# Kernel optimization log

Measured on AMD Instinct MI355X. Metric: run time of the kernel, lower is better.

The kernel has to match this reference:

```python
"""Two-layer hybrid decoder trunk (causal), all SEQ positions at once.

Layer 0 (even): RMSNorm -> ONE combined input projection whose columns are
partitioned between two parallel head groups:
  A: chunked gMLP spatial gating (16 channel groups, causal 128x128 position
     mixing inside each 128-position chunk), widened by a SiLU gate path,
  B: Mamba-2 SSD (32 heads x 64, 4 B/C groups, state 128, causal depthwise
     conv on x/B/C, chunked scan, SiLU-gated grouped RMSNorm),
  branch outputs concatenated -> ONE output projection -> residual add.
Layer 1 (odd): RMSNorm -> one projection to q1/q2, k1/k2, v and a SiLU gate ->
  differential attention (16 heads, ALiBi on both softmax maps, learned lambda,
  per-head RMSNorm * (1 - lambda_init)) -> gate -> output projection -> residual.
Final RMSNorm.

Input x: (BATCH, SEQ, D_MODEL) float32. Output: (BATCH, SEQ, D_MODEL).
"""
import math
import jax, jax.numpy as jnp
from jax import lax

D_MODEL = 2048
BATCH = 8
SEQ = 2048
DEPTH = 2

CHUNK = 128
NORM_EPS = 1e-5

GMLP_WIDTH = D_MODEL
GMLP_GROUPS = 16
GMLP_GROUP_DIM = GMLP_WIDTH // GMLP_GROUPS
SSD_WIDTH = D_MODEL
SSD_HEAD_DIM = 64
SSD_HEADS = SSD_WIDTH // SSD_HEAD_DIM
SSD_GROUPS = 4
SSD_STATE = 128
SSD_CONV = 4
SSD_BC_DIM = SSD_GROUPS * SSD_STATE
SSD_CONV_DIM = SSD_WIDTH + 2 * SSD_BC_DIM
EVEN_MIX = GMLP_WIDTH + SSD_WIDTH
EVEN_SPLITS = (2 * GMLP_WIDTH,
               3 * GMLP_WIDTH,
               3 * GMLP_WIDTH + SSD_WIDTH,
               3 * GMLP_WIDTH + SSD_WIDTH + SSD_CONV_DIM)
EVEN_IN = EVEN_SPLITS[-1] + SSD_HEADS

DIFF_HEADS = 16
DIFF_HEAD_DIM = 64
DIFF_V_DIM = 2 * DIFF_HEAD_DIM
DIFF_WIDTH = DIFF_HEADS * DIFF_V_DIM
ODD_IN = 4 * DIFF_WIDTH


def rms_norm(x, g):
    xf = x.astype(jnp.float32)
    y = xf * lax.rsqrt(jnp.mean(xf * xf, axis=-1, keepdims=True) + NORM_EPS)
    return (y * g.astype(jnp.float32)).astype(x.dtype)


def layer_norm(x, g, b):
    xf = x.astype(jnp.float32)
    mu = jnp.mean(xf, axis=-1, keepdims=True)
    var = jnp.mean(jnp.square(xf - mu), axis=-1, keepdims=True)
    y = (xf - mu) * lax.rsqrt(var + NORM_EPS)
    return (y * g.astype(jnp.float32) + b.astype(jnp.float32)).astype(x.dtype)


def gated_group_rms_norm(y, z, g, n_groups):
    yz = y.astype(jnp.float32) * jax.nn.silu(z.astype(jnp.float32))
    shp = yz.shape
    yz = yz.reshape(shp[:-1] + (n_groups, shp[-1] // n_groups))
    yz = yz * lax.rsqrt(jnp.mean(yz * yz, axis=-1, keepdims=True) + NORM_EPS)
    return (yz.reshape(shp) * g.astype(jnp.float32)).astype(z.dtype)


def causal_depthwise_conv(x, w, bias):
    k = w.shape[0]
    out = lax.conv_general_dilated(
        x, w[:, None, :].astype(x.dtype), window_strides=(1,),
        padding=((k - 1, 0),), dimension_numbers=('NWC', 'WIO', 'NWC'),
        feature_group_count=x.shape[-1])
    return out + bias.astype(x.dtype)


def ssd_chunked_scan(x, dt, a, bmat, cmat):
    """Mamba-2 SSD. x: (b,L,H,P); dt: (b,L,H) f32; a: (H,) f32 (negative);
    bmat, cmat: (b,L,G,N). Head h uses group h // (H // G). Returns (b,L,H,P) f32."""
    b, L, H, P = x.shape
    G, N = bmat.shape[2], bmat.shape[3]
    R = H // G
    nc = L // CHUNK
    xdt = (x.astype(jnp.float32) * dt[..., None]).reshape(b, nc, CHUNK, G, R, P)
    adt = (dt * a).reshape(b, nc, CHUNK, G, R)
    a_cum = jnp.cumsum(adt, axis=2)
    bm = bmat.astype(jnp.float32).reshape(b, nc, CHUNK, G, N)
    cm = cmat.astype(jnp.float32).reshape(b, nc, CHUNK, G, N)
    causal = jnp.tril(jnp.ones((CHUNK, CHUNK), dtype=bool))
    seg = a_cum[:, :, :, None] - a_cum[:, :, None, :]
    decay = jnp.exp(jnp.where(causal[None, None, :, :, None, None], seg, -jnp.inf))
    cb = jnp.einsum('bclgn,bcsgn->bclsg', cm, bm)
    y_diag = jnp.einsum('bclsg,bclsgr,bcsgrp->bclgrp', cb, decay, xdt)
    decay_to_end = jnp.exp(a_cum[:, :, -1:] - a_cum)
    states = jnp.einsum('bclgn,bclgr,bclgrp->bcgrpn', bm, decay_to_end, xdt)
    chunk_decay = jnp.exp(a_cum[:, :, -1])

    def step(carry, inp):
        st, dec = inp
        return carry * dec[..., None, None] + st, carry

    init = jnp.zeros((b, G, R, P, N), jnp.float32)
    _, prev = lax.scan(step, init, (jnp.moveaxis(states, 1, 0), jnp.moveaxis(chunk_decay, 1, 0)))
    prev = jnp.moveaxis(prev, 0, 1)
    y_off = jnp.einsum('bclgn,bcgrpn,bclgr->bclgrp', cm, prev, jnp.exp(a_cum))
    return (y_diag + y_off).reshape(b, L, H, P)


def even_layer(x, norm_g, w_in, gmlp_ln_g, gmlp_ln_b, spatial_w, spatial_b,
               conv_w, conv_b, dt_bias, a_log, d_skip, ssm_norm_g, w_out):
    b, L, _ = x.shape
    h = rms_norm(x, norm_g)
    proj = h @ w_in.astype(h.dtype)
    uv, z_a, z_b, xbc, dt_raw = jnp.split(proj, list(EVEN_SPLITS), axis=-1)

    u, v = jnp.split(jax.nn.gelu(uv), 2, axis=-1)
    v = layer_norm(v, gmlp_ln_g, gmlp_ln_b)
    nc = L // CHUNK
    v = v.reshape(b, nc, CHUNK, GMLP_GROUPS, GMLP_GROUP_DIM)
    causal = jnp.tril(jnp.ones((CHUNK, CHUNK), dtype=bool))
    w_s = jnp.where(causal[None], spatial_w, 0).astype(v.dtype)
    v_mix = jnp.einsum('gts,bnsgc->bntgc', w_s, v) + spatial_b.T.astype(v.dtype)[None, None, :, :, None]
    y_a = u * v_mix.reshape(b, L, GMLP_WIDTH) * jax.nn.silu(z_a)

    xbc = jax.nn.silu(causal_depthwise_conv(xbc, conv_w, conv_b))
    xs, bmat, cmat = jnp.split(xbc, [SSD_WIDTH, SSD_WIDTH + SSD_BC_DIM], axis=-1)
    xs = xs.reshape(b, L, SSD_HEADS, SSD_HEAD_DIM)
    bmat = bmat.reshape(b, L, SSD_GROUPS, SSD_STATE)
    cmat = cmat.reshape(b, L, SSD_GROUPS, SSD_STATE)
    dt = jax.nn.softplus(dt_raw.astype(jnp.float32) + dt_bias.astype(jnp.float32))
    a = -jnp.exp(a_log.astype(jnp.float32))
    y = ssd_chunked_scan(xs, dt, a, bmat, cmat) + d_skip.astype(jnp.float32)[:, None] * xs.astype(jnp.float32)
    y_b = gated_group_rms_norm(y.reshape(b, L, SSD_WIDTH), z_b, ssm_norm_g, SSD_GROUPS)

    y_cat = jnp.concatenate([y_a, y_b.astype(y_a.dtype)], axis=-1)
    return x + (y_cat @ w_out.astype(y_cat.dtype)).astype(x.dtype)


def odd_layer(x, norm_g, w_in, lambda_q1, lambda_k1, lambda_q2, lambda_k2,
              subln_g, w_out, layer_idx):
    b, L, _ = x.shape
    h = rms_norm(x, norm_g)
    proj = h @ w_in.astype(h.dtype)
    q, k, v, gate = jnp.split(proj, 4, axis=-1)
    q = q.reshape(b, L, DIFF_HEADS, 2, DIFF_HEAD_DIM).transpose(0, 2, 3, 1, 4)
    k = k.reshape(b, L, DIFF_HEADS, 2, DIFF_HEAD_DIM).transpose(0, 2, 3, 1, 4)
    v = v.reshape(b, L, DIFF_HEADS, DIFF_V_DIM).transpose(0, 2, 1, 3)

    lambda_init = 0.8 - 0.6 * math.exp(-0.3 * layer_idx)
    lam = (jnp.exp(jnp.sum(lambda_q1.astype(jnp.float32) * lambda_k1.astype(jnp.float32)))
           - jnp.exp(jnp.sum(lambda_q2.astype(jnp.float32) * lambda_k2.astype(jnp.float32)))
           + lambda_init)
    slopes = 2.0 ** (-8.0 * (jnp.arange(DIFF_HEADS, dtype=jnp.float32) + 1.0) / DIFF_HEADS)
    scale = DIFF_HEAD_DIM ** -0.5

    outs = []
    for i in range(L // CHUNK):
        n_k = (i + 1) * CHUNK
        q_blk = q[:, :, :, i * CHUNK:n_k]
        s = jnp.einsum('bhiqd,bhikd->bhiqk', q_blk, k[:, :, :, :n_k]).astype(jnp.float32) * scale
        q_pos = i * CHUNK + jnp.arange(CHUNK)
        dist = (q_pos[:, None] - jnp.arange(n_k)[None, :]).astype(jnp.float32)
        s = s - slopes[:, None, None, None] * dist
        s = jnp.where(dist >= 0, s, -jnp.inf)
        p = jax.nn.softmax(s, axis=-1)
        attn = p[:, :, 0] - lam * p[:, :, 1]
        outs.append(jnp.einsum('bhqk,bhkv->bhqv', attn.astype(v.dtype), v[:, :, :n_k]))
    o = jnp.concatenate(outs, axis=2)
    o = rms_norm(o, subln_g) * (1.0 - lambda_init)
    o = o.transpose(0, 2, 1, 3).reshape(b, L, DIFF_WIDTH) * jax.nn.silu(gate)
    return x + (o @ w_out.astype(o.dtype)).astype(x.dtype)


def setup_inputs(seed: int = 0) -> dict:
    key = jax.random.key(seed)
    ks = jax.random.split(key, 24)
    f32 = jnp.float32
    nrm = lambda k, shp, s: jax.random.normal(k, shp, f32) * s
    x = jax.random.normal(ks[0], (BATCH, SEQ, D_MODEL), f32)
    causal = jnp.tril(jnp.ones((CHUNK, CHUNK), f32))
    dt = jnp.exp(jax.random.uniform(ks[9], (SSD_HEADS,), f32) * (math.log(0.1) - math.log(0.001)) + math.log(0.001))
    return {
        "x": x,
        "l0_norm_g": 1.0 + nrm(ks[1], (D_MODEL,), 0.02),
        "l0_w_in": nrm(ks[2], (D_MODEL, EVEN_IN), D_MODEL ** -0.5),
        "l0_gmlp_ln_g": 1.0 + nrm(ks[3], (GMLP_WIDTH,), 0.02),
        "l0_gmlp_ln_b": nrm(ks[4], (GMLP_WIDTH,), 0.02),
        "l0_spatial_w": nrm(ks[5], (GMLP_GROUPS, CHUNK, CHUNK), 1.0) * causal * lax.rsqrt(jnp.arange(1, CHUNK + 1, dtype=f32))[:, None],
        "l0_spatial_b": 1.0 + nrm(ks[6], (GMLP_GROUPS, CHUNK), 0.1),
        "l0_conv_w": nrm(ks[7], (SSD_CONV, SSD_CONV_DIM), SSD_CONV ** -0.5),
        "l0_conv_b": nrm(ks[8], (SSD_CONV_DIM,), 0.02),
        "l0_dt_bias": dt + jnp.log(-jnp.expm1(-dt)),
        "l0_a_log": jnp.log(jax.random.uniform(ks[10], (SSD_HEADS,), f32, 1.0, 16.0)),
        "l0_d_skip": 1.0 + nrm(ks[11], (SSD_HEADS,), 0.1),
        "l0_ssm_norm_g": 1.0 + nrm(ks[12], (SSD_WIDTH,), 0.02),
        "l0_w_out": nrm(ks[13], (EVEN_MIX, D_MODEL), EVEN_MIX ** -0.5),
        "l1_norm_g": 1.0 + nrm(ks[14], (D_MODEL,), 0.02),
        "l1_w_in": nrm(ks[15], (D_MODEL, ODD_IN), D_MODEL ** -0.5),
        "l1_lambda_q1": nrm(ks[16], (DIFF_HEAD_DIM,), 0.1),
        "l1_lambda_k1": nrm(ks[17], (DIFF_HEAD_DIM,), 0.1),
        "l1_lambda_q2": nrm(ks[18], (DIFF_HEAD_DIM,), 0.1),
        "l1_lambda_k2": nrm(ks[19], (DIFF_HEAD_DIM,), 0.1),
        "l1_subln_g": 1.0 + nrm(ks[20], (DIFF_V_DIM,), 0.02),
        "l1_w_out": nrm(ks[21], (DIFF_WIDTH, D_MODEL), DIFF_WIDTH ** -0.5),
        "final_norm_g": 1.0 + nrm(ks[22], (D_MODEL,), 0.02),
    }


def reference(x, l0_norm_g, l0_w_in, l0_gmlp_ln_g, l0_gmlp_ln_b, l0_spatial_w,
              l0_spatial_b, l0_conv_w, l0_conv_b, l0_dt_bias, l0_a_log, l0_d_skip,
              l0_ssm_norm_g, l0_w_out, l1_norm_g, l1_w_in, l1_lambda_q1,
              l1_lambda_k1, l1_lambda_q2, l1_lambda_k2, l1_subln_g, l1_w_out,
              final_norm_g):
    for layer in range(DEPTH):
        if layer % 2 == 0:
            x = even_layer(x, l0_norm_g, l0_w_in, l0_gmlp_ln_g, l0_gmlp_ln_b,
                           l0_spatial_w, l0_spatial_b, l0_conv_w, l0_conv_b,
                           l0_dt_bias, l0_a_log, l0_d_skip, l0_ssm_norm_g, l0_w_out)
        else:
            x = odd_layer(x, l1_norm_g, l1_w_in, l1_lambda_q1, l1_lambda_k1,
                          l1_lambda_q2, l1_lambda_k2, l1_subln_g, l1_w_out, layer)
    return rms_norm(x, final_norm_g)
```

## Files before the change

### kernel.hip

```cpp
#include <hip/hip_runtime.h>
#include <hip/hip_cooperative_groups.h>
#include <cstdio>
#include <cstdint>
#include <cmath>
namespace cg = cooperative_groups;
namespace pg8 {
#define PG8_LAS __attribute__((address_space(3)))
typedef unsigned short bf16_t;
typedef short bf16x8 __attribute__((ext_vector_type(8)));
typedef float f32x4 __attribute__((ext_vector_type(4)));
typedef unsigned u32x4 __attribute__((ext_vector_type(4)));
constexpr int BM = 256, BK = 64, HALF = 128, HTB = HALF * BK * 2  , STAGE_BYTES = 8 * HTB, NXCD = 8, WGM = 8;

__host__ __device__ __forceinline__ int lds_byte(int r, int c) { const int st = (r >> 4) * 2 + (c >> 5), rr = r & 15, cc = c & 31, ob = rr * 64 + cc * 2; return st * 1024 + (ob ^ (((ob >> 9) & 1) << 5)); }
__host__ __device__ __forceinline__ void stage_rc(int b, int& R, int& C) { const int st = b / 1024, sb = b % 1024, swz = sb ^ (((sb >> 9) & 1) << 5); R = (st >> 1) * 16 + swz / 64; C = (st & 1) * 32 + (swz % 64) / 2; }
__host__ __device__ __forceinline__ int perm32(int rho) { const int n = rho >> 4, i = rho & 15; return 8 * (i >> 2) + 4 * n + (i & 3); }

struct Unit { int pm, pn; };
struct Gemm { const bf16_t* A; const bf16_t* Bt; int M, N, K; };

struct StaticOrder {
    int nM, nN, nwg, G, c;
    __host__ __device__ void init(int M, int N, int G_, int c_) { nM = M / BM; nN = N / BM; nwg = nM * nN; G = G_; c = c_; }
    __host__ __device__ bool next(int i, Unit& u) const {
// ... 114 lines not shown
    if constexpr (!ALIGN_EPI) { if (wr == 0) PG8_BAR; }
    PG8_BAR;
    if constexpr (Epi::AFTER_DRAIN) { E.fused(acc, cur, wr, wc, fr, fq, lds, wid, lane); S.done(cur); }
#undef PG8_SA
#undef PG8_SB
#undef PG8_STAGE
#undef PG8_LDA
#undef PG8_LDB
#undef PG8_MMA
#undef PG8_WAIT_V
#undef PG8_WAIT_L
#undef PG8_BAR
#undef PG8_SCHED
}
}

#define LAS __attribute__((address_space(3)))
typedef unsigned short bf16;
typedef unsigned u32x4 __attribute__((ext_vector_type(4)));
typedef unsigned u32x2 __attribute__((ext_vector_type(2)));
typedef float f32x4 __attribute__((ext_vector_type(4)));
typedef float f32x16 __attribute__((ext_vector_type(16)));
typedef short bf16x8 __attribute__((ext_vector_type(8)));

constexpr int M = 16384, DM = 2048, SEQ = 2048, NBATCH = 8, NCH = 16;
constexpr int N0P = 11264, N0R = 11296;
constexpr float EPS = 1e-5f;
constexpr float LOG2E = 1.4426950408889634f;
constexpr float QSCALE = 0.125f * LOG2E;
constexpr float LAMBDA_INIT = 0.35550906f;
constexpr size_t MiB = 1u << 20;
constexpr size_t WS_ST0 = 0, WS_ST1 = 128 * 1024, WS_ST2 = 192 * 1024, WS_CD = 256 * 1024, WS_LAM = 300 * 1024;
constexpr size_t WS_DT = 1 * MiB, WS_WSP = 3 * MiB, WS_W0IN = 4 * MiB, WS_W0OUT = 49 * MiB, WS_W1IN = 65 * MiB, WS_W1OUT = 97 * MiB;
constexpr size_t WS_YCAT = 105 * MiB, WS_ZA = 233 * MiB, WS_V = 297 * MiB, WS_H0 = 361 * MiB, WS_XT = 425 * MiB, WS_CN = 489 * MiB, WS_END = 505 * MiB;
constexpr size_t WS_Q = WS_YCAT, WS_K = WS_YCAT + 64 * MiB, WS_X1 = WS_ZA, WS_STATES = WS_V, WS_VT = WS_H0, WS_X1B = WS_H0, WS_O = WS_H0, WS_VV = WS_XT;
constexpr size_t DO_XBC = 0, DO_BN = 96 * MiB, DO_BT = 112 * MiB, DO_PREV = 0, DO_G = 0;
constexpr int LDS_BYTES = 147456;

__device__ __forceinline__ unsigned pk2(float lo, float hi) {
    typedef float f2 __attribute__((ext_vector_type(2))); typedef __bf16 b2 __attribute__((ext_vector_type(2)));
    f2 v = {lo, hi}; b2 b = __builtin_convertvector(v, b2); return __builtin_bit_cast(unsigned, b);
}
__device__ __forceinline__ float bflo(unsigned u) { return __uint_as_float(u << 16); }
__device__ __forceinline__ float bfhi(unsigned u) { return __uint_as_float(u & 0xffff0000u); }
__device__ __forceinline__ void unpack8(u32x4 r, float* f) { f[0] = bflo(r.x); f[1] = bfhi(r.x); f[2] = bflo(r.y); f[3] = bfhi(r.y); f[4] = bflo(r.z); f[5] = bfhi(r.z); f[6] = bflo(r.w); f[7] = bfhi(r.w); }
__device__ __forceinline__ u32x4 pack8(const float* f) { u32x4 o; o.x = pk2(f[0], f[1]); o.y = pk2(f[2], f[3]); o.z = pk2(f[4], f[5]); o.w = pk2(f[6], f[7]); return o; }
__device__ __forceinline__ float fexp2(float x) { return __builtin_amdgcn_exp2f(x); }
__device__ __forceinline__ float gelu_f(float x) { const float z = 1.5957691216057308f * (x + 0.044715f * x * x * x); return x * __builtin_amdgcn_rcpf(1.0f + __expf(-z)); }
__device__ __forceinline__ float silu_f(float x) { return x * __builtin_amdgcn_rcpf(1.0f + __expf(-x)); }
__device__ __forceinline__ int crow(int r, int h) { return (r & 3) + 8 * (r >> 2) + 4 * h; }
__device__ __forceinline__ f32x16 mfma32(bf16x8 a, bf16x8 b, f32x16 c) { return __builtin_amdgcn_mfma_f32_32x32x16_bf16(a, b, c, 0, 0, 0); }
__device__ __forceinline__ bf16x8 ld_frag16(const bf16* p) { return __builtin_bit_cast(bf16x8, *(const u32x4*)p); }
__device__ __forceinline__ bf16x8 ld_frag8x2(const bf16* p) { const u32x2 lo = *(const u32x2*)p, hi = *(const u32x2*)(p + 8); u32x4 v; v.x = lo.x; v.y = lo.y; v.z = hi.x; v.w = hi.y; return __builtin_bit_cast(bf16x8, v); }
__device__ __forceinline__ bf16x8 pack_frag(const f32x16& x, int s) {
    u32x4 v; v.x = pk2(x[8 * s], x[8 * s + 1]); v.y = pk2(x[8 * s + 2], x[8 * s + 3]); v.z = pk2(x[8 * s + 4], x[8 * s + 5]); v.w = pk2(x[8 * s + 6], x[8 * s + 7]); return __builtin_bit_cast(bf16x8, v);
}
__device__ __forceinline__ float wave_sum(float v) {
#pragma unroll
// ... 68 lines not shown
    }
};

__device__ __forceinline__ void dt_tasks(const PT& p, int lane, int wave) {
    if (wave >= 2) return;
    unsigned char* ws = p.ws; const bf16* H0 = (const bf16*)(ws + WS_H0); const bf16* Wdt = (const bf16*)(ws + WS_W0IN) + (size_t)11264 * 2048; float* DT = (float*)(ws + WS_DT);
    const int r32 = lane & 31, h = lane >> 5;
    for (int task = wave * gridDim.x + blockIdx.x; task < 512; task += 2 * gridDim.x) {
        const bf16* ap = Wdt + (size_t)r32 * 2048 + 8 * h; const bf16* bp = H0 + (size_t)(task * 32 + r32) * 2048 + 8 * h;
        f32x16 acc;
#pragma unroll
        for (int i = 0; i < 16; ++i) acc[i] = 0.f;
#pragma unroll 8
        for (int st = 0; st < 128; ++st) acc = mfma32(ld_frag16(ap + 16 * st), ld_frag16(bp + 16 * st), acc);
#pragma unroll
        for (int qd = 0; qd < 4; ++qd) {
            const int j0 = 8 * qd + 4 * h; const f32x4 bb = *(const f32x4*)(p.in[9] + j0); f32x4 v;
#pragma unroll
            for (int j = 0; j < 4; ++j) { const float x = acc[4 * qd + j] + bb[j]; v[j] = x > 20.f ? x : log1pf(__expf(x)); }
            *(f32x4*)(DT + (size_t)(task * 32 + r32) * 32 + j0) = v;
        }
    }
}

struct EpiRes {
    static constexpr bool PERM = true, AFTER_DRAIN = false;
    const float* resid; float* outf; bf16* outb; float* stats;
    __device__ __forceinline__ void operator()(const f32x4 (&acc)[2][2][4][2], const pg8::Unit& u, int wr, int wc, int fr, int fq) const {
        const int row0 = u.pm * 256 + wr * 64 + fr, col0 = u.pn * 256 + wc * 32 + 8 * fq;
#pragma unroll
        for (int ai = 0; ai < 2; ++ai)
#pragma unroll
            for (int m = 0; m < 4; ++m) {
                const int row = row0 + ai * 128 + m * 16; const size_t off = (size_t)row * 2048 + col0;
                float ss = 0.f;
#pragma unroll
                for (int bj = 0; bj < 2; ++bj) {
                    const f32x4 r0 = *(const f32x4*)(resid + off + bj * 128) + acc[ai][bj][m][0], r1 = *(const f32x4*)(resid + off + bj * 128 + 4) + acc[ai][bj][m][1];
                    *(f32x4*)(outf + off + bj * 128) = r0; *(f32x4*)(outf + off + bj * 128 + 4) = r1;
                    ss += (r0[0] * r0[0] + r0[1] * r0[1]) + (r0[2] * r0[2] + r0[3] * r0[3]) + (r1[0] * r1[0] + r1[1] * r1[1]) + (r1[2] * r1[2] + r1[3] * r1[3]);
                    if (outb) { u32x4 w; w.x = pk2(r0[0], r0[1]); w.y = pk2(r0[2], r0[3]); w.z = pk2(r1[0], r1[1]); w.w = pk2(r1[2], r1[3]); *(u32x4*)(outb + off + bj * 128) = w; }
                }
                ss += __shfl_xor(ss, 16); ss += __shfl_xor(ss, 32);
                if (fq == 0) atomic_addf(stats + row, ss);
            }
    }
};

struct EpiIn1 {
    static constexpr bool PERM = true, AFTER_DRAIN = false;
    bf16 *q, *k, *v, *g; const float* stats1;
    __device__ __forceinline__ void operator()(const f32x4 (&acc)[2][2][4][2], const pg8::Unit& u, int wr, int wc, int fr, int fq) const {
        const int seg = u.pn >> 3, row0 = u.pm * 256 + wr * 64 + fr, col0 = (u.pn & 7) * 256 + wc * 32 + 8 * fq;
        bf16* base = seg == 0 ? q : (seg == 1 ? k : (seg == 2 ? v : g));
        const float sc = seg == 0 ? QSCALE : 1.f;
#pragma unroll
        for (int ai = 0; ai < 2; ++ai)
#pragma unroll
            for (int m = 0; m < 4; ++m) {
                const int row = row0 + ai * 128 + m * 16;
                const float rs = rsqrtf(stats1[row] * (1.f / 2048.f) + EPS) * sc;
                bf16* rowp = base + (size_t)row * 2048 + col0;
// ... 47 lines not shown
        const int e = i * 8, t = (e >> 7) & 127, s0 = e & 127; const float* src = p.in[5] + e; float v[8];
#pragma unroll
        for (int j = 0; j < 8; ++j) v[j] = (s0 + j <= t) ? src[j] : 0.f;
        ((u32x4*)(ws + WS_WSP))[i] = pack8(v);
    }
    const float* g0 = p.in[1]; bf16* H0 = (bf16*)(ws + WS_H0);
    for (int m = gw; m < M; m += NGW) {
        const f32x4* xr = (const f32x4*)(p.in[0] + (size_t)m * 2048) + lane; f32x4 v[8]; float s = 0.f;
#pragma unroll
        for (int j = 0; j < 8; ++j) { v[j] = xr[64 * j]; s += (v[j].x * v[j].x + v[j].y * v[j].y) + (v[j].z * v[j].z + v[j].w * v[j].w); }
        const float rs = rsqrtf(wave_sum(s) * (1.f / 2048.f) + EPS);
        u32x2* o = (u32x2*)(H0 + (size_t)m * 2048) + lane;
#pragma unroll
        for (int j = 0; j < 8; ++j) { const f32x4 g = ((const f32x4*)g0)[lane + 64 * j]; u32x2 w; w.x = pk2(v[j].x * rs * g.x, v[j].y * rs * g.y); w.y = pk2(v[j].z * rs * g.z, v[j].w * rs * g.w); o[64 * j] = w; }
    }
}

__device__ __forceinline__ void phase_layout(const PT& p, int tid) {
    unsigned char* ws = p.ws; unsigned char* dob = (unsigned char*)p.out;
    const bf16* Vb = (const bf16*)(ws + WS_V); const float* st0 = (const float*)(ws + WS_ST0);
    const bf16* XBC = (const bf16*)(dob + DO_XBC);
    bf16 *vT = (bf16*)(ws + WS_VT), *xT = (bf16*)(ws + WS_XT), *Bn = (bf16*)(dob + DO_BN), *BT = (bf16*)(dob + DO_BT), *Cn = (bf16*)(ws + WS_CN);
    const int t = tid & 255, so = t >> 4, co = t & 15;
    for (int pi = blockIdx.x * 2 + (tid >> 8); pi < 128 * 40; pi += gridDim.x * 2) {
        const int bc = pi / 40, k = pi % 40; const int tok0 = bc * 128 + so * 8;
        float o[8][8];
        if (k < 16) {
            const int ch0 = k * 128 + co * 8;
            float g[8], bb[8];
#pragma unroll
            for (int j = 0; j < 8; ++j) { g[j] = p.in[3][ch0 + j]; bb[j] = p.in[4][ch0 + j]; }
#pragma unroll
            for (int i = 0; i < 8; ++i) {
                const int row = tok0 + i; float f[8]; unpack8(*(const u32x4*)(Vb + (size_t)row * 2048 + ch0), f);
                const float mu = st0[2 * row] * (1.f / 2048.f), var = st0[2 * row + 1] * (1.f / 2048.f) - mu * mu, rs = rsqrtf(fmaxf(var, 0.f) + EPS);
#pragma unroll
                for (int j = 0; j < 8; ++j) o[i][j] = (f[j] - mu) * rs * g[j] + bb[j];
            }
#pragma unroll
            for (int j = 0; j < 8; ++j) { float c8[8];
#pragma unroll
                for (int i = 0; i < 8; ++i) c8[i] = o[i][j];
                *(u32x4*)(vT + ((size_t)bc * 2048 + ch0 + j) * 128 + so * 8) = pack8(c8); }
        } else {
            const int sc0 = (k - 16) * 128 + co * 8;
            float cw[4][8], cb[8];
#pragma unroll
            for (int j = 0; j < 8; ++j) { cb[j] = p.in[8][sc0 + j];
// ... 31 lines not shown
#pragma unroll
                    for (int i = 0; i < 8; ++i) c8[i] = o[i][j];
                    *(u32x4*)(BT + ((size_t)bc * 512 + n0 + j) * 128 + so * 8) = pack8(c8); }
            } else {
                const int n0 = sc0 - 2560;
#pragma unroll
                for (int i = 0; i < 8; ++i) *(u32x4*)(Cn + (size_t)(tok0 + i) * 512 + n0) = pack8(o[i]);
            }
        }
    }
}

__device__ __forceinline__ void chunk_cumsum(const float* DT, const float* a_log, int tok0, int hh, int lane, float& d0, float& d1, float& c0, float& c1, float& tot) {
    d0 = DT[(size_t)(tok0 + 2 * lane) * 32 + hh]; d1 = DT[(size_t)(tok0 + 2 * lane + 1) * 32 + hh];
    const float A = -__expf(a_log[hh]); const float x0 = d0 * A, x1 = d1 * A; float ps = x0 + x1;
#pragma unroll
    for (int o = 1; o < 64; o <<= 1) { const float t = __shfl_up(ps, o); if (lane >= o) ps += t; }
    c1 = ps; c0 = ps - x1; tot = __shfl(ps, 63);
}

__device__ __forceinline__ void phase_mix(const PT& p, LAS unsigned char* lds, int tid, int lane, int wave) {
    unsigned char* ws = p.ws; unsigned char* dob = (unsigned char*)p.out;
    const int r32 = lane & 31, h = lane >> 5;
    bf16* Ycat = (bf16*)(ws + WS_YCAT); const bf16* ZA = (const bf16*)(ws + WS_ZA); const bf16* vT = (const bf16*)(ws + WS_VT); const bf16* Wsp = (const bf16*)(ws + WS_WSP);
    const bf16* xT = (const bf16*)(ws + WS_XT); const bf16* BT = (const bf16*)(dob + DO_BT); const float* DT = (const float*)(ws + WS_DT);
    bf16* ST = (bf16*)(ws + WS_STATES); float* CD = (float*)(ws + WS_CD);
    LAS float* wtab = (LAS float*)lds;
    constexpr int NG = 128 * 16, NS = NBATCH * 15 * 4;
    for (int it = blockIdx.x; it < NG + NS; it += gridDim.x) {
        if (it < NG) {
            const int bc = it >> 4, g = it & 15, cb = wave & 3, th = wave >> 2;
            const int ch0 = g * 128 + cb * 32;
            const bf16* ap = vT + ((size_t)bc * 2048 + ch0 + r32) * 128 + 8 * h;
            f32x16 acc[2];
#pragma unroll
            for (int i = 0; i < 16; ++i) { acc[0][i] = 0.f; acc[1][i] = 0.f; }
#pragma unroll
            for (int st = 0; st < 8; ++st) {
                const bf16x8 a = ld_frag16(ap + 16 * st);
#pragma unroll
                for (int t2 = 0; t2 < 2; ++t2) { const int tb = 2 * th + t2;
                    if (st < 2 * (tb + 1)) { const bf16x8 b = ld_frag16(Wsp + ((size_t)g * 128 + tb * 32 + r32) * 128 + 16 * st + 8 * h); acc[t2] = mfma32(a, b, acc[t2]); } }
            }
#pragma unroll
            for (int t2 = 0; t2 < 2; ++t2) {
                const int t = (2 * th + t2) * 32 + r32; const size_t tok = (size_t)bc * 128 + t; const float sb = p.in[6][g * 128 + t];
#pragma unroll
                for (int qd = 0; qd < 4; ++qd) {
                    const int ch = ch0 + 8 * qd + 4 * h;
                    u32x2* up = (u32x2*)(Ycat + tok * 4096 + ch); const u32x2 uu = *up, zz = *(const u32x2*)(ZA + tok * 2048 + ch);
                    const float y0 = bflo(uu.x) * (acc[t2][4 * qd] + sb) * bflo(zz.x), y1 = bfhi(uu.x) * (acc[t2][4 * qd + 1] + sb) * bfhi(zz.x);
                    const float y2 = bflo(uu.y) * (acc[t2][4 * qd + 2] + sb) * bflo(zz.y), y3 = bfhi(uu.y) * (acc[t2][4 * qd + 3] + sb) * bfhi(zz.y);
                    u32x2 w; w.x = pk2(y0, y1); w.y = pk2(y2, y3); *up = w;
                }
            }
        } else {
            const int id = it - NG, b = id / 60, c = (id / 4) % 15, grp = id & 3; const int bc = b * 16 + c, tok0 = bc * 128;
            __syncthreads();
            { const int hh = grp * 8 + wave; float d0, d1, c0, c1, tot; chunk_cumsum(DT, p.in[10], tok0, hh, lane, d0, d1, c0, c1, tot);
              wtab[wave * 128 + 2 * lane] = d0 * __expf(tot - c0); wtab[wave * 128 + 2 * lane + 1] = d1 * __expf(tot - c1);
              if (lane == 0) CD[bc * 32 + hh] = __expf(tot); }
            __syncthreads();
// ... 51 lines not shown
    const bf16* PV = (const bf16*)(dob + DO_PREV); const float* DT = (const float*)(ws + WS_DT);
    LAS float* acum = (LAS float*)lds; LAS float* dtt = acum + 1024; LAS float* ssqp = dtt + 1024;
    for (int it = blockIdx.x; it < 128 * 4; it += gridDim.x) {
        const int bc = it >> 2, grp = it & 3, tok0 = bc * 128;
        __syncthreads();
        { const int hh = grp * 8 + wave; float d0, d1, c0, c1, tot; chunk_cumsum(DT, p.in[10], tok0, hh, lane, d0, d1, c0, c1, tot);
          acum[wave * 128 + 2 * lane] = c0; acum[wave * 128 + 2 * lane + 1] = c1; dtt[wave * 128 + 2 * lane] = d0; dtt[wave * 128 + 2 * lane + 1] = d1; }
        __syncthreads();
        const int pb = wave >> 2, lb = wave & 3, l = lb * 32 + r32; const size_t tok = (size_t)tok0 + l;
        bf16x8 cf[8];
#pragma unroll
        for (int st = 0; st < 8; ++st) cf[st] = ld_frag16(Cn + tok * 512 + grp * 128 + 16 * st + 8 * h);
        f32x16 X[4];
#pragma unroll
        for (int sb = 0; sb < 4; ++sb) {
#pragma unroll
            for (int i = 0; i < 16; ++i) X[sb][i] = 0.f;
            if (sb <= lb) {
#pragma unroll
                for (int st = 0; st < 8; ++st) X[sb] = mfma32(ld_frag16(Bn + ((size_t)tok0 + sb * 32 + r32) * 512 + grp * 128 + 16 * st + 8 * h), cf[st], X[sb]);
            }
        }
        float ssq = 0.f;
#pragma unroll 1
        for (int r = 0; r < 8; ++r) {
            const int hh = grp * 8 + r;
            f32x16 acc;
#pragma unroll
            for (int i = 0; i < 16; ++i) acc[i] = 0.f;
            const bf16* pp = PV + ((size_t)(bc * 32 + hh) * 64 + pb * 32 + r32) * 128 + 8 * h;
#pragma unroll
            for (int st = 0; st < 8; ++st) acc = mfma32(ld_frag16(pp + 16 * st), cf[st], acc);
            const float al = acum[r * 128 + l]; const float el = __expf(al);
#pragma unroll
            for (int i = 0; i < 16; ++i) acc[i] *= el;
            const bf16* xrow = xT + ((size_t)bc * 2048 + hh * 64 + pb * 32 + r32) * 128 + 4 * h;
#pragma unroll
            for (int sb = 0; sb < 4; ++sb) {
                if (sb <= lb) {
                    f32x16 mm;
#pragma unroll
                    for (int qd = 0; qd < 4; ++qd) {
                        const int s0 = sb * 32 + 8 * qd + 4 * h;
                        const f32x4 as = *(const LAS f32x4*)(acum + r * 128 + s0), ds = *(const LAS f32x4*)(dtt + r * 128 + s0);
#pragma unroll
                        for (int j = 0; j < 4; ++j) { const float v = X[sb][4 * qd + j] * __expf(al - as[j]) * ds[j]; mm[4 * qd + j] = (s0 + j <= l) ? v : 0.f; }
                    }
#pragma unroll
                    for (int s2 = 0; s2 < 2; ++s2) acc = mfma32(ld_frag8x2(xrow + sb * 32 + 16 * s2), pack_frag(mm, s2), acc);
                }
            }
            const float dsk = p.in[11][hh];
#pragma unroll
            for (int qd = 0; qd < 4; ++qd) {
                const int ch = hh * 64 + pb * 32 + 8 * qd + 4 * h;
                const bf16* xc = xT + ((size_t)bc * 2048 + ch) * 128 + l;
                u32x2* yp = (u32x2*)(Ycat + tok * 4096 + 2048 + ch); const u32x2 zz = *yp;
                const float y0 = (acc[4 * qd] + dsk * bflo((unsigned)xc[0])) * bflo(zz.x), y1 = (acc[4 * qd + 1] + dsk * bflo((unsigned)xc[128])) * bfhi(zz.x);
                const float y2 = (acc[4 * qd + 2] + dsk * bflo((unsigned)xc[256])) * bflo(zz.y), y3 = (acc[4 * qd + 3] + dsk * bflo((unsigned)xc[384])) * bfhi(zz.y);
                ssq += (y0 * y0 + y1 * y1) + (y2 * y2 + y3 * y3);
                u32x2 w; w.x = pk2(y0, y1); w.y = pk2(y2, y3); *yp = w;
            }
        }
        ssq += __shfl_xor(ssq, 32);
        if (h == 0) ssqp[pb * 128 + l] = ssq;
        __syncthreads();
        const float rs = rsqrtf((ssqp[l] + ssqp[128 + l]) * (1.f / 512.f) + EPS);
#pragma unroll 1
        for (int r = 0; r < 8; ++r) {
#pragma unroll
            for (int qd = 0; qd < 4; ++qd) {
                const int ch = (grp * 8 + r) * 64 + pb * 32 + 8 * qd + 4 * h;
                u32x2* yp = (u32x2*)(Ycat + tok * 4096 + 2048 + ch); const u32x2 yy = *yp; const f32x4 g = *(const f32x4*)(p.in[12] + ch);
                u32x2 w; w.x = pk2(bflo(yy.x) * rs * g.x, bfhi(yy.x) * rs * g.y); w.y = pk2(bflo(yy.y) * rs * g.z, bfhi(yy.y) * rs * g.w); *yp = w;
            }
        }
    }
}

constexpr int AK_PITCH = 272, AV_PITCH = 272, A_KOFF = 0, A_VOFF = 128 * AK_PITCH, A_STAGE = A_VOFF + 128 * AV_PITCH;
static_assert(2 * A_STAGE <= PTAB_OFF && 4 * 16384 <= A_STAGE, "attention LDS map");
typedef short v4i16_t __attribute__((ext_vector_type(4)));
__device__ __forceinline__ float max3f(float a, float b, float c) { return fmaxf(fmaxf(a, b), c); }
__device__ __forceinline__ void attn_unit(const PT& p, LAS unsigned char* lds, int tid, int lane, int wave, int b, int hd, int qb, float lam) {
    unsigned char* ws = p.ws;
    const bf16* Qb = (const bf16*)(ws + WS_Q); const bf16* Kb = (const bf16*)(ws + WS_K); const bf16* Vb = (const bf16*)(ws + WS_VV); const bf16* Gb = (const bf16*)((unsigned char*)p.out + DO_G);
    bf16* Ob = (bf16*)(ws + WS_O);
    const int r32 = lane & 31, h = lane >> 5, mp = wave >> 2, wq = wave & 3;
    const int qw0 = qb * 128 + 32 * wq, q = qw0 + r32; const unsigned tokq = (unsigned)(b * SEQ + q), tokb = (unsigned)(b * SEQ);
    const float slope2 = fexp2(-0.5f * (float)(hd + 1)) * LOG2E;
    bf16x8 qf[4];
#pragma unroll
    for (int ds = 0; ds < 4; ++ds) qf[ds] = ld_frag16(Qb + (tokq * 2048u + (unsigned)(hd * 128 + mp * 64 + 16 * ds + 8 * h)));
    float mrun = -INFINITY, lsum = 0.f;
    f32x16 oT[4];
#pragma unroll
    for (int db = 0; db < 4; ++db)
#pragma unroll
        for (int i = 0; i < 16; ++i) oT[db][i] = 0.f;
    const int ntiles = qb + 1;
    u32x4 preV[4], preK[4];
#define PREFETCH(t) do { \
        _Pragma("unroll") for (int i_ = 0; i_ < 4; ++i_) { const int pid_ = tid + 512 * i_, row_ = pid_ >> 4, c16_ = pid_ & 15; const unsigned go_ = (tokb + (unsigned)((t) * 128 + row_)) * 2048u + (unsigned)(hd * 128 + 8 * c16_); \
            preK[i_] = *(const u32x4*)(Kb + go_); preV[i_] = *(const u32x4*)(Vb + go_); } \
    } while (0)
    PREFETCH(0);
    const LAS unsigned char* kbase0 = lds + A_KOFF + r32 * AK_PITCH + (mp * 64 + 8 * h) * 2;
    const LAS unsigned char* vbase0 = lds + A_VOFF + (4 * h + ((lane & 15) >> 2)) * AV_PITCH + ((lane >> 4) & 1) * 32 + (lane & 3) * 8;
#define STAGE_WRITE(stg) do { \
        _Pragma("unroll") for (int i_ = 0; i_ < 4; ++i_) { const int pid_ = tid + 512 * i_, row_ = pid_ >> 4, c16_ = pid_ & 15; \
            *(LAS u32x4*)(lds + (stg) * A_STAGE + A_KOFF + row_ * AK_PITCH + 16 * c16_) = preK[i_]; *(LAS u32x4*)(lds + (stg) * A_STAGE + A_VOFF + row_ * AV_PITCH + 16 * c16_) = preV[i_]; } \
    } while (0)
    __syncthreads();
    STAGE_WRITE(0);
    asm volatile("" : "+v"(qf[0]), "+v"(qf[1]), "+v"(qf[2]), "+v"(qf[3]));
    __syncthreads();
#pragma unroll 1
    for (int t = 0; t < ntiles; ++t) {
        const int stg = t & 1;
        if (t + 1 < ntiles) PREFETCH(t + 1);
        const LAS unsigned char* kbase = kbase0 + stg * A_STAGE; const LAS unsigned char* vbase = vbase0 + stg * A_STAGE;
        const bool diag = (t == qb);
#pragma unroll 1
        for (int sub = 0; sub < 2; ++sub) {
            const int nact = diag ? min(2, max(0, wq + 1 - 2 * sub)) : 2;
            if (nact > 0) {
                const float bq = slope2 * (float)(t * 128 + sub * 64 + 4 * h - q);
                const LAS unsigned char* kb0 = kbase + sub * 64 * AK_PITCH; const LAS unsigned char* vb0 = vbase + sub * 64 * AV_PITCH;
                f32x16 s[2];
#pragma unroll
                for (int kb = 0; kb < 2; ++kb) {
                    if (kb < nact) {
                        const float bk = bq + slope2 * (float)(32 * kb);
#pragma unroll
                        for (int i = 0; i < 16; ++i) s[kb][i] = bk + slope2 * (float)((i & 3) + 8 * (i >> 2));
#pragma unroll
                        for (int ds = 0; ds < 4; ++ds) s[kb] = mfma32(__builtin_bit_cast(bf16x8, *(const LAS u32x4*)(kb0 + kb * 32 * AK_PITCH + ds * 32)), qf[ds], s[kb]);
                    } else {
#pragma unroll
                        for (int i = 0; i < 16; ++i) s[kb][i] = -INFINITY;
                    }
                }
                if (diag) {
#pragma unroll
                    for (int kb = 0; kb < 2; ++kb) if (2 * sub + kb == wq) {
#pragma unroll
                        for (int i = 0; i < 16; ++i) if (crow(i, h) > r32) s[kb][i] = -INFINITY; }
                }
                float mx = -INFINITY;
#pragma unroll
                for (int kb = 0; kb < 2; ++kb)
#pragma unroll
                    for (int i = 0; i < 16; i += 2) mx = max3f(mx, s[kb][i], s[kb][i + 1]);
                mx = fmaxf(mx, __shfl_xor(mx, 32));
                const float mnew = fmaxf(mrun, mx), alpha = fexp2(mrun - mnew); mrun = mnew;
                float rs = 0.f;
#pragma unroll
                for (int kb = 0; kb < 2; ++kb)
// ... 170 lines not shown
#define TLW int tid_ = threadIdx.x; asm volatile("" : "+v"(tid_)); const int tid = tid_, lane = tid & 63, wave = __builtin_amdgcn_readfirstlane(tid >> 6); (void)tid; (void)lane; (void)wave
#define GRIDV const int G = gridDim.x, c = blockIdx.x
    if (PH(0)) { PT p; TLW; phase0(p, lds, tid, lane, wave); }
    grid.sync();
    if (PH(1)) {
        PT p; GRIDV; unsigned char* ws = p.ws; unsigned char* dob = (unsigned char*)p.out;
        pg8::Gemm g{(const pg8::bf16_t*)(ws + WS_H0), (const pg8::bf16_t*)(ws + WS_W0IN), M, N0P, 2048}; pg8::StaticOrder S; S.init(M, N0P, G, c);
        EpiIn0 E{(bf16*)(ws + WS_YCAT), (bf16*)(ws + WS_V), (bf16*)(ws + WS_ZA), (bf16*)(dob + DO_XBC), (float*)(ws + WS_ST0)};
        pg8::gemm_phase<EpiIn0, pg8::StaticOrder, true, true>(lds, g, S, E);
        { TLW; dt_tasks(p, lane, wave); }
    }
    xcd_barrier(bar);
    if (PH(2)) { PT p; TLW; phase_layout(p, tid); }
    xcd_barrier(bar);
    if (PH(3)) { PT p; TLW; phase_mix(p, lds, tid, lane, wave); }
    xcd_barrier(bar);
    if (PH(4)) { PT p; TLW; phase_scan(p, tid); }
    xcd_barrier(bar);
    if (PH(5)) { PT p; TLW; phase_ssd_y(p, lds, tid, lane, wave); }
    xcd_barrier(bar);
    if (PH(6)) {
        PT p; GRIDV; unsigned char* ws = p.ws;
        pg8::Gemm g{(const pg8::bf16_t*)(ws + WS_YCAT), (const pg8::bf16_t*)(ws + WS_W0OUT), M, 2048, 4096}; pg8::StaticOrder S; S.init(M, 2048, G, c);
        EpiRes E{p.in[0], (float*)(ws + WS_X1), (bf16*)(ws + WS_X1B), (float*)(ws + WS_ST1)};
        pg8::gemm_phase<EpiRes, pg8::StaticOrder, true, true>(lds, g, S, E);
    }
    xcd_barrier(bar);
    if (PH(6)) {
        PT p; GRIDV; unsigned char* ws = p.ws; unsigned char* dob = (unsigned char*)p.out;
        pg8::Gemm g{(const pg8::bf16_t*)(ws + WS_X1B), (const pg8::bf16_t*)(ws + WS_W1IN), M, 8192, 2048}; pg8::StaticOrder S; S.init(M, 8192, G, c);
        EpiIn1 E{(bf16*)(ws + WS_Q), (bf16*)(ws + WS_K), (bf16*)(ws + WS_VV), (bf16*)(dob + DO_G), (const float*)(ws + WS_ST1)};
        pg8::gemm_phase<EpiIn1, pg8::StaticOrder, true, true>(lds, g, S, E);
    }
    xcd_barrier(bar);
    if (PH(7)) { PT p; TLW; phase_attn(p, lds, tid, lane, wave); }
    xcd_barrier(bar);
    if (PH(8)) {
        PT p; GRIDV; unsigned char* ws = p.ws;
        pg8::Gemm g{(const pg8::bf16_t*)(ws + WS_O), (const pg8::bf16_t*)(ws + WS_W1OUT), M, 2048, 2048}; pg8::StaticOrder S; S.init(M, 2048, G, c);
        EpiRes E{(const float*)(ws + WS_X1), p.out, nullptr, (float*)(ws + WS_ST2)};
        pg8::gemm_phase<EpiRes, pg8::StaticOrder, true, true>(lds, g, S, E);
    }
    xcd_barrier(bar);
    if (PH(9)) { PT p; TLW; phase_final(p, lane, wave); }
}

extern "C" void kernel_launch(void* const* d_in, const int* in_sizes, int n_in, void* d_out, int out_size, void* d_ws, size_t ws_size, hipStream_t stream) {
    static int grid = 0;
    if (grid == 0) {
        if (n_in != 23 || out_size != M * DM || ws_size < WS_END) { fprintf(stderr, "kernel_launch: unexpected shapes (n_in %d out %d ws %zu)\n", n_in, out_size, ws_size); grid = -1; return; }
        int dev = 0, cus = 0, per_cu = 0;
        hipGetDevice(&dev); hipDeviceGetAttribute(&cus, hipDeviceAttributeMultiprocessorCount, dev);
        hipFuncSetAttribute((const void*)fwd_megakernel, hipFuncAttributeMaxDynamicSharedMemorySize, LDS_BYTES);
        hipOccupancyMaxActiveBlocksPerMultiprocessor(&per_cu, (const void*)fwd_megakernel, 512, LDS_BYTES);
        if (per_cu < 1) { fprintf(stderr, "kernel_launch: occupancy query says %d blocks per CU\n", per_cu); per_cu = 1; }
        (void)hipGetLastError();
        grid = cus;
    }
    if (grid < 0) return;
    Params p{};
    for (int i = 0; i < 23; ++i) p.in[i] = (const float*)d_in[i];
    p.out = (float*)d_out; p.ws = (unsigned char*)d_ws;
    if (hipMemsetAsync((char*)d_ws + WS_BAR, 0, XCD_BAR_WORDS * 4, stream) != hipSuccess) { fprintf(stderr, "kernel_launch: memset of the barrier words failed\n"); return; }
    void* args[] = {&p};
// ... 4 lines not shown
```

Measured before the change: 2.586 ms.

## Drop fp32 residual copy, fuse gMLP layernorm into mix, fold D-skip into scan

The layer-0 output projection now writes only a bf16 residual. The layer-1 output epilogue reads that bf16 residual instead of an fp32 copy, which removes a large fp32 write and read at the cost of residual precision. The gMLP LayerNorm and transpose move out of the layout phase into phase_mix: V is normalized from stored stats into LDS and read with ds_read_tr16 transposed loads, so layout handles only the SSD channels. The SSD D-skip term is folded into the diagonal of the intra-chunk matrix, removing strided xT reads in the epilogue. There are also small attention ALiBi FMA tweaks and a loop unroll change.

```diff
diff --git a/kernel.hip b/kernel.hip
--- a/kernel.hip
+++ b/kernel.hip
@@ -160,6 +160,7 @@
 typedef float f32x4 __attribute__((ext_vector_type(4)));
 typedef float f32x16 __attribute__((ext_vector_type(16)));
 typedef short bf16x8 __attribute__((ext_vector_type(8)));
+typedef short v4i16_t __attribute__((ext_vector_type(4)));
 
 constexpr int M = 16384, DM = 2048, SEQ = 2048, NBATCH = 8, NCH = 16;
 constexpr int N0P = 11264, N0R = 11296;
@@ -171,7 +172,7 @@
 constexpr size_t WS_ST0 = 0, WS_ST1 = 128 * 1024, WS_ST2 = 192 * 1024, WS_CD = 256 * 1024, WS_LAM = 300 * 1024;
 constexpr size_t WS_DT = 1 * MiB, WS_WSP = 3 * MiB, WS_W0IN = 4 * MiB, WS_W0OUT = 49 * MiB, WS_W1IN = 65 * MiB, WS_W1OUT = 97 * MiB;
 constexpr size_t WS_YCAT = 105 * MiB, WS_ZA = 233 * MiB, WS_V = 297 * MiB, WS_H0 = 361 * MiB, WS_XT = 425 * MiB, WS_CN = 489 * MiB, WS_END = 505 * MiB;
-constexpr size_t WS_Q = WS_YCAT, WS_K = WS_YCAT + 64 * MiB, WS_X1 = WS_ZA, WS_STATES = WS_V, WS_VT = WS_H0, WS_X1B = WS_H0, WS_O = WS_H0, WS_VV = WS_XT;
+constexpr size_t WS_Q = WS_YCAT, WS_K = WS_YCAT + 64 * MiB, WS_X1 = WS_ZA, WS_STATES = WS_V, WS_VT = WS_H0, WS_X1B = WS_H0, WS_O = WS_ZA, WS_VV = WS_XT;
 constexpr size_t DO_XBC = 0, DO_BN = 96 * MiB, DO_BT = 112 * MiB, DO_PREV = 0, DO_G = 0;
 constexpr int LDS_BYTES = 147456;
 
@@ -286,10 +287,9 @@
         }
     }
 }
-
-struct EpiRes {
+template <bool RB16> struct EpiResT {
     static constexpr bool PERM = true, AFTER_DRAIN = false;
-    const float* resid; float* outf; bf16* outb; float* stats;
+    const void* resid; float* outf; bf16* outb; float* stats;
     __device__ __forceinline__ void operator()(const f32x4 (&acc)[2][2][4][2], const pg8::Unit& u, int wr, int wc, int fr, int fq) const {
         const int row0 = u.pm * 256 + wr * 64 + fr, col0 = u.pn * 256 + wc * 32 + 8 * fq;
 #pragma unroll
@@ -300,8 +300,11 @@
                 float ss = 0.f;
 #pragma unroll
                 for (int bj = 0; bj < 2; ++bj) {
-                    const f32x4 r0 = *(const f32x4*)(resid + off + bj * 128) + acc[ai][bj][m][0], r1 = *(const f32x4*)(resid + off + bj * 128 + 4) + acc[ai][bj][m][1];
-                    *(f32x4*)(outf + off + bj * 128) = r0; *(f32x4*)(outf + off + bj * 128 + 4) = r1;
+                    f32x4 r0, r1;
+                    if (RB16) { float f[8]; unpack8(*(const u32x4*)((const bf16*)resid + off + bj * 128), f); r0 = (f32x4){f[0], f[1], f[2], f[3]}; r1 = (f32x4){f[4], f[5], f[6], f[7]}; }
+                    else { r0 = *(const f32x4*)((const float*)resid + off + bj * 128); r1 = *(const f32x4*)((const float*)resid + off + bj * 128 + 4); }
+                    r0 = r0 + acc[ai][bj][m][0]; r1 = r1 + acc[ai][bj][m][1];
+                    if (outf) { *(f32x4*)(outf + off + bj * 128) = r0; *(f32x4*)(outf + off + bj * 128 + 4) = r1; }
                     ss += (r0[0] * r0[0] + r0[1] * r0[1]) + (r0[2] * r0[2] + r0[3] * r0[3]) + (r1[0] * r1[0] + r1[1] * r1[1]) + (r1[2] * r1[2] + r1[3] * r1[3]);
                     if (outb) { u32x4 w; w.x = pk2(r0[0], r0[1]); w.y = pk2(r0[2], r0[3]); w.z = pk2(r1[0], r1[1]); w.w = pk2(r1[2], r1[3]); *(u32x4*)(outb + off + bj * 128) = w; }
                 }
@@ -395,8 +398,8 @@
     const bf16* XBC = (const bf16*)(dob + DO_XBC);
     bf16 *vT = (bf16*)(ws + WS_VT), *xT = (bf16*)(ws + WS_XT), *Bn = (bf16*)(dob + DO_BN), *BT = (bf16*)(dob + DO_BT), *Cn = (bf16*)(ws + WS_CN);
     const int t = tid & 255, so = t >> 4, co = t & 15;
-    for (int pi = blockIdx.x * 2 + (tid >> 8); pi < 128 * 40; pi += gridDim.x * 2) {
-        const int bc = pi / 40, k = pi % 40; const int tok0 = bc * 128 + so * 8;
+    for (int pi = blockIdx.x * 2 + (tid >> 8); pi < 128 * 24; pi += gridDim.x * 2) {
+        const int bc = pi / 24, k = 16 + pi % 24; const int tok0 = bc * 128 + so * 8;
         float o[8][8];
         if (k < 16) {
             const int ch0 = k * 128 + co * 8;
@@ -474,7 +477,7 @@
 __device__ __forceinline__ void phase_mix(const PT& p, LAS unsigned char* lds, int tid, int lane, int wave) {
     unsigned char* ws = p.ws; unsigned char* dob = (unsigned char*)p.out;
     const int r32 = lane & 31, h = lane >> 5;
-    bf16* Ycat = (bf16*)(ws + WS_YCAT); const bf16* ZA = (const bf16*)(ws + WS_ZA); const bf16* vT = (const bf16*)(ws + WS_VT); const bf16* Wsp = (const bf16*)(ws + WS_WSP);
+    bf16* Ycat = (bf16*)(ws + WS_YCAT); const bf16* ZA = (const bf16*)(ws + WS_ZA); const bf16* Vb = (const bf16*)(ws + WS_V); const float* st0 = (const float*)(ws + WS_ST0); const bf16* Wsp = (const bf16*)(ws + WS_WSP);
     const bf16* xT = (const bf16*)(ws + WS_XT); const bf16* BT = (const bf16*)(dob + DO_BT); const float* DT = (const float*)(ws + WS_DT);
     bf16* ST = (bf16*)(ws + WS_STATES); float* CD = (float*)(ws + WS_CD);
     LAS float* wtab = (LAS float*)lds;
@@ -483,13 +486,30 @@
         if (it < NG) {
             const int bc = it >> 4, g = it & 15, cb = wave & 3, th = wave >> 2;
             const int ch0 = g * 128 + cb * 32;
-            const bf16* ap = vT + ((size_t)bc * 2048 + ch0 + r32) * 128 + 8 * h;
+            __syncthreads();
+            {
+                const int c16 = tid & 15; float lg[8], lb[8];
+#pragma unroll
+                for (int j = 0; j < 8; ++j) { lg[j] = p.in[3][g * 128 + 8 * c16 + j]; lb[j] = p.in[4][g * 128 + 8 * c16 + j]; }
+#pragma unroll
+                for (int i = 0; i < 4; ++i) {
+                    const int row = (tid >> 4) + 32 * i; const size_t tokr = (size_t)bc * 128 + row;
+                    float f[8]; unpack8(*(const u32x4*)(Vb + tokr * 2048 + g * 128 + 8 * c16), f);
+                    const float mu = st0[2 * tokr] * (1.f / 2048.f), var = st0[2 * tokr + 1] * (1.f / 2048.f) - mu * mu, rs = rsqrtf(fmaxf(var, 0.f) + EPS);
+#pragma unroll
+                    for (int j = 0; j < 8; ++j) f[j] = (f[j] - mu) * rs * lg[j] + lb[j];
+                    *(LAS u32x4*)(lds + row * 272 + 16 * c16) = pack8(f);
+                }
+            }
+            __syncthreads();
+            const LAS unsigned char* ap = lds + (8 * h + ((lane & 15) >> 2)) * 272 + (cb * 32 + 16 * ((lane >> 4) & 1)) * 2 + (lane & 3) * 8;
             f32x16 acc[2];
 #pragma unroll
             for (int i = 0; i < 16; ++i) { acc[0][i] = 0.f; acc[1][i] = 0.f; }
 #pragma unroll
             for (int st = 0; st < 8; ++st) {
-                const bf16x8 a = ld_frag16(ap + 16 * st);
+                const v4i16_t lo = __builtin_amdgcn_ds_read_tr16_b64_v4i16((LAS v4i16_t*)(ap + 16 * st * 272)), hi = __builtin_amdgcn_ds_read_tr16_b64_v4i16((LAS v4i16_t*)(ap + (16 * st + 4) * 272));
+                const bf16x8 a = {lo[0], lo[1], lo[2], lo[3], hi[0], hi[1], hi[2], hi[3]};
 #pragma unroll
                 for (int t2 = 0; t2 < 2; ++t2) { const int tb = 2 * th + t2;
                     if (st < 2 * (tb + 1)) { const bf16x8 b = ld_frag16(Wsp + ((size_t)g * 128 + tb * 32 + r32) * 128 + 16 * st + 8 * h); acc[t2] = mfma32(a, b, acc[t2]); } }
@@ -587,7 +607,7 @@
             }
         }
         float ssq = 0.f;
-#pragma unroll 1
+#pragma unroll 2
         for (int r = 0; r < 8; ++r) {
             const int hh = grp * 8 + r;
             f32x16 acc;
@@ -596,7 +616,7 @@
             const bf16* pp = PV + ((size_t)(bc * 32 + hh) * 64 + pb * 32 + r32) * 128 + 8 * h;
 #pragma unroll
             for (int st = 0; st < 8; ++st) acc = mfma32(ld_frag16(pp + 16 * st), cf[st], acc);
-            const float al = acum[r * 128 + l]; const float el = __expf(al);
+            const float al = acum[r * 128 + l]; const float el = __expf(al); const float dsk = p.in[11][hh];
 #pragma unroll
             for (int i = 0; i < 16; ++i) acc[i] *= el;
             const bf16* xrow = xT + ((size_t)bc * 2048 + hh * 64 + pb * 32 + r32) * 128 + 4 * h;
@@ -609,20 +629,18 @@
                         const int s0 = sb * 32 + 8 * qd + 4 * h;
                         const f32x4 as = *(const LAS f32x4*)(acum + r * 128 + s0), ds = *(const LAS f32x4*)(dtt + r * 128 + s0);
 #pragma unroll
-                        for (int j = 0; j < 4; ++j) { const float v = X[sb][4 * qd + j] * __expf(al - as[j]) * ds[j]; mm[4 * qd + j] = (s0 + j <= l) ? v : 0.f; }
+                        for (int j = 0; j < 4; ++j) { const float v = X[sb][4 * qd + j] * __expf(al - as[j]) * ds[j]; mm[4 * qd + j] = (s0 + j < l) ? v : ((s0 + j == l) ? v + dsk : 0.f); }
                     }
 #pragma unroll
                     for (int s2 = 0; s2 < 2; ++s2) acc = mfma32(ld_frag8x2(xrow + sb * 32 + 16 * s2), pack_frag(mm, s2), acc);
                 }
             }
-            const float dsk = p.in[11][hh];
 #pragma unroll
             for (int qd = 0; qd < 4; ++qd) {
                 const int ch = hh * 64 + pb * 32 + 8 * qd + 4 * h;
-                const bf16* xc = xT + ((size_t)bc * 2048 + ch) * 128 + l;
                 u32x2* yp = (u32x2*)(Ycat + tok * 4096 + 2048 + ch); const u32x2 zz = *yp;
-                const float y0 = (acc[4 * qd] + dsk * bflo((unsigned)xc[0])) * bflo(zz.x), y1 = (acc[4 * qd + 1] + dsk * bflo((unsigned)xc[128])) * bfhi(zz.x);
-                const float y2 = (acc[4 * qd + 2] + dsk * bflo((unsigned)xc[256])) * bflo(zz.y), y3 = (acc[4 * qd + 3] + dsk * bflo((unsigned)xc[384])) * bfhi(zz.y);
+                const float y0 = acc[4 * qd] * bflo(zz.x), y1 = acc[4 * qd + 1] * bfhi(zz.x);
+                const float y2 = acc[4 * qd + 2] * bflo(zz.y), y3 = acc[4 * qd + 3] * bfhi(zz.y);
                 ssq += (y0 * y0 + y1 * y1) + (y2 * y2 + y3 * y3);
                 u32x2 w; w.x = pk2(y0, y1); w.y = pk2(y2, y3); *yp = w;
             }
@@ -645,7 +663,6 @@
 
 constexpr int AK_PITCH = 272, AV_PITCH = 272, A_KOFF = 0, A_VOFF = 128 * AK_PITCH, A_STAGE = A_VOFF + 128 * AV_PITCH;
 static_assert(2 * A_STAGE <= PTAB_OFF && 4 * 16384 <= A_STAGE, "attention LDS map");
-typedef short v4i16_t __attribute__((ext_vector_type(4)));
 __device__ __forceinline__ float max3f(float a, float b, float c) { return fmaxf(fmaxf(a, b), c); }
 __device__ __forceinline__ void attn_unit(const PT& p, LAS unsigned char* lds, int tid, int lane, int wave, int b, int hd, int qb, float lam) {
     unsigned char* ws = p.ws;
@@ -690,15 +707,16 @@
         for (int sub = 0; sub < 2; ++sub) {
             const int nact = diag ? min(2, max(0, wq + 1 - 2 * sub)) : 2;
             if (nact > 0) {
-                const float bq = slope2 * (float)(t * 128 + sub * 64 + 4 * h - q);
+                float sl = slope2; asm volatile("" : "+v"(sl));
+                const float bq = sl * (float)(t * 128 + sub * 64 + 4 * h - q);
                 const LAS unsigned char* kb0 = kbase + sub * 64 * AK_PITCH; const LAS unsigned char* vb0 = vbase + sub * 64 * AV_PITCH;
                 f32x16 s[2];
 #pragma unroll
                 for (int kb = 0; kb < 2; ++kb) {
                     if (kb < nact) {
-                        const float bk = bq + slope2 * (float)(32 * kb);
-#pragma unroll
-                        for (int i = 0; i < 16; ++i) s[kb][i] = bk + slope2 * (float)((i & 3) + 8 * (i >> 2));
+                        const float bk = bq + sl * (float)(32 * kb);
+#pragma unroll
+                        for (int i = 0; i < 16; ++i) s[kb][i] = __builtin_fmaf(sl, (float)((i & 3) + 8 * (i >> 2)), bk);
 #pragma unroll
                         for (int ds = 0; ds < 4; ++ds) s[kb] = mfma32(__builtin_bit_cast(bf16x8, *(const LAS u32x4*)(kb0 + kb * 32 * AK_PITCH + ds * 32)), qf[ds], s[kb]);
                     } else {
@@ -915,8 +933,8 @@
     if (PH(6)) {
         PT p; GRIDV; unsigned char* ws = p.ws;
         pg8::Gemm g{(const pg8::bf16_t*)(ws + WS_YCAT), (const pg8::bf16_t*)(ws + WS_W0OUT), M, 2048, 4096}; pg8::StaticOrder S; S.init(M, 2048, G, c);
-        EpiRes E{p.in[0], (float*)(ws + WS_X1), (bf16*)(ws + WS_X1B), (float*)(ws + WS_ST1)};
-        pg8::gemm_phase<EpiRes, pg8::StaticOrder, true, true>(lds, g, S, E);
+        EpiResT<false> E{p.in[0], nullptr, (bf16*)(ws + WS_X1B), (float*)(ws + WS_ST1)};
+        pg8::gemm_phase<EpiResT<false>, pg8::StaticOrder, true, true>(lds, g, S, E);
     }
     xcd_barrier(bar);
     if (PH(6)) {
@@ -931,8 +949,8 @@
     if (PH(8)) {
         PT p; GRIDV; unsigned char* ws = p.ws;
         pg8::Gemm g{(const pg8::bf16_t*)(ws + WS_O), (const pg8::bf16_t*)(ws + WS_W1OUT), M, 2048, 2048}; pg8::StaticOrder S; S.init(M, 2048, G, c);
-        EpiRes E{(const float*)(ws + WS_X1), p.out, nullptr, (float*)(ws + WS_ST2)};
-        pg8::gemm_phase<EpiRes, pg8::StaticOrder, true, true>(lds, g, S, E);
+        EpiResT<true> E{(const void*)(ws + WS_X1B), p.out, nullptr, (float*)(ws + WS_ST2)};
+        pg8::gemm_phase<EpiResT<true>, pg8::StaticOrder, true, true>(lds, g, S, E);
     }
     xcd_barrier(bar);
     if (PH(9)) { PT p; TLW; phase_final(p, lane, wave); }
```

Measured after the change: 2.531 ms. 2.1% less time.
